# Kernel tuning notes

Hardware: AMD Instinct MI355X
Metric: run time of the kernel (lower is better)

The kernel has to match this reference:

```python
import jax, jax.numpy as jnp
from jax import lax

D_MODEL = 1024
BATCH = 8
SEQ = 2048
DEPTH = 2
DEC_BATCH = 32
DEC_SEQ = 8
PAST_LEN = 8192

HEAD_DIM = 64
POOL_WIDTH = D_MODEL // 4
POOL_WINDOWS = (2, 4, 8, 16)
POOL_GROUP = POOL_WIDTH // len(POOL_WINDOWS)
POOL_HIST = max(POOL_WINDOWS) - 1
ATTN_WIDTH = 3 * D_MODEL // 8
DIL_PAIRS = ((128, 1), (512, 4), (2048, 16))
N_DIL = len(DIL_PAIRS)
ATTN_HEADS = ATTN_WIDTH // HEAD_DIM
HEADS_PER_DIL = ATTN_HEADS // N_DIL
ATTN_OUT = HEADS_PER_DIL * HEAD_DIM
CONV_WIDTH = D_MODEL - POOL_WIDTH - ATTN_WIDTH
CONV_K = 3
ROPE_DIM = HEAD_DIM // 4
ROPE_THETA = 500000.0
D_FF = 4 * D_MODEL
IN_COLS = POOL_WIDTH + 3 * ATTN_WIDTH + 3 * CONV_WIDTH
MIX_OUT = POOL_WIDTH + ATTN_OUT + CONV_WIDTH
EPS = 1e-6
NEG_INF = -1e30


def rmsnorm(x, g):
    xf = x.astype(jnp.float32)
    y = xf * lax.rsqrt(jnp.mean(xf * xf, axis=-1, keepdims=True) + EPS)
    return (y * g.astype(jnp.float32)).astype(x.dtype)


def partial_rope(x, pos):
    half = ROPE_DIM // 2
    inv = jnp.power(jnp.float32(ROPE_THETA), -jnp.arange(half, dtype=jnp.float32) / half)
    ang = pos.astype(jnp.float32)[:, None] * inv[None, :]
    cos = jnp.cos(ang)[:, None, :]
    sin = jnp.sin(ang)[:, None, :]
    xf = x.astype(jnp.float32)
    x1 = xf[..., :half]
    x2 = xf[..., half:ROPE_DIM]
    out = jnp.concatenate([x1 * cos - x2 * sin, x2 * cos + x1 * sin, xf[..., ROPE_DIM:]], axis=-1)
    return out.astype(x.dtype)


def softmax_stats(s):
    m = jnp.max(s, axis=-1, keepdims=True)
    p = jnp.exp(s - m)
    den = jnp.sum(p, axis=-1, keepdims=True)
    return p / den, (m + jnp.log(den))[..., 0]


def pool_mix(u_hist, u_new, pos, pool_w, pool_scale):
    n, t, c = u_new.shape
    u_ext = jnp.concatenate([u_hist, u_new], axis=1).astype(jnp.float32)
    cs = jnp.concatenate([jnp.zeros((n, 1, c), jnp.float32), jnp.cumsum(u_ext, axis=1)], axis=1)
    end = cs[:, POOL_HIST + 1:]
    uf = u_new.astype(jnp.float32)
    outs = []
    for j, w in enumerate(POOL_WINDOWS):
        sl = slice(j * POOL_GROUP, (j + 1) * POOL_GROUP)
        win_sum = end[..., sl] - cs[:, POOL_HIST + 1 - w:POOL_HIST + 1 - w + t, sl]
        cnt = jnp.minimum(pos + 1, w).astype(jnp.float32)[None, :, None]
        outs.append(win_sum / cnt - uf[..., sl])
    d = jnp.stack(outs, axis=2).astype(u_new.dtype)
    y = jnp.einsum("ntgc,gcd->ntgd", d, pool_w).reshape(n, t, POOL_WIDTH)
    return y * pool_scale


def conv_mix(z_hist, z_new, conv_w):
    t = z_new.shape[1]
    z_ext = jnp.concatenate([z_hist, z_new], axis=1)
    return sum(conv_w[i] * z_ext[:, i:i + t] for i in range(CONV_K))


def band_attn(q, k, v, n_back):
    n, l, h, dh = q.shape
    qb_len = n_back
    nb = -(-l // qb_len)
    lp = nb * qb_len
    pad = ((0, 0), (0, lp - l), (0, 0), (0, 0))

    def blocks(a):
        return jnp.pad(a, pad).reshape(n, nb, qb_len, h, dh)

    def with_prev(a):
        prev = jnp.concatenate([jnp.zeros_like(a[:, :1]), a[:, :-1]], axis=1)
        return jnp.concatenate([prev, a], axis=2)

    qb = blocks(q)
    kk = with_prev(blocks(k))
    vv = with_prev(blocks(v))
    s = jnp.einsum("nbqhd,nbkhd->nbhqk", qb, kk, preferred_element_type=jnp.float32) * (HEAD_DIM ** -0.5)
    qi = jnp.arange(qb_len)[:, None]
    ki = jnp.arange(2 * qb_len)[None, :]
    dist = qi + qb_len - ki
    blk = jnp.arange(nb)[:, None, None]
    valid = (dist >= 0) & (dist <= n_back) & (blk * qb_len - qb_len + ki >= 0)
    s = jnp.where(valid[None, :, None], s, NEG_INF)
    p, lse = softmax_stats(s)
    o = jnp.einsum("nbhqk,nbkhd->nbqhd", p, vv.astype(jnp.float32)).reshape(n, lp, h, dh)[:, :l]
    lse = lse.transpose(0, 1, 3, 2).reshape(n, lp, h)[:, :l]
    return o, lse


def dilated_prompt(q, k, v, window, dil):
    b, s, h, dh = q.shape
    m = s // dil

    def to_res(a):
        return a.reshape(b, m, dil, h, dh).transpose(0, 2, 1, 3, 4).reshape(b * dil, m, h, dh)

    o, lse = band_attn(to_res(q), to_res(k), to_res(v), window // dil)
    o = o.reshape(b, dil, m, h, dh).transpose(0, 2, 1, 3, 4).reshape(b, s, h, dh)
    lse = lse.reshape(b, dil, m, h).transpose(0, 2, 1, 3).reshape(b, s, h)
    return o, lse


def dilated_sample(q, k_ext, v_ext, start_pos, window, dil):
    t = q.shape[1]
    n_keys = window // dil + 1
    idx = window + jnp.arange(t)[:, None] - dil * jnp.arange(n_keys)[None, :]
    kg = k_ext[:, idx]
    vg = v_ext[:, idx]
    s = jnp.einsum("nthd,ntjhd->nthj", q, kg, preferred_element_type=jnp.float32) * (HEAD_DIM ** -0.5)
    valid = (start_pos - window + idx) >= 0
    s = jnp.where(valid[None, :, None, :], s, NEG_INF)
    p, lse = softmax_stats(s)
    o = jnp.einsum("nthj,ntjhd->nthd", p, vg.astype(jnp.float32))
    return o, lse


def trunk_layer(x, pos, is_prompt, pool_hist, conv_hist, kv_bufs,
                norm1_g, w_in, q_norm_g, k_norm_g, pool_w, pool_scale, conv_w,
                w_out, norm2_g, w_up, w_down):
    n, t, _ = x.shape
    h = rmsnorm(x, norm1_g)
    proj = jnp.einsum("ntd,dc->ntc", h, w_in)
    cuts = [POOL_WIDTH, POOL_WIDTH + ATTN_WIDTH, POOL_WIDTH + 2 * ATTN_WIDTH, POOL_WIDTH + 3 * ATTN_WIDTH,
            POOL_WIDTH + 3 * ATTN_WIDTH + CONV_WIDTH, POOL_WIDTH + 3 * ATTN_WIDTH + 2 * CONV_WIDTH]
    u, q, k, v, gb, gc, gh = jnp.split(proj, cuts, axis=-1)

    y_pool = pool_mix(pool_hist, u, pos, pool_w, pool_scale)
    new_pool = jnp.concatenate([pool_hist, u], axis=1)[:, -POOL_HIST:]

    q = partial_rope(rmsnorm(q.reshape(n, t, ATTN_HEADS, HEAD_DIM), q_norm_g), pos)
    k = partial_rope(rmsnorm(k.reshape(n, t, ATTN_HEADS, HEAD_DIM), k_norm_g), pos)
    v = v.reshape(n, t, ATTN_HEADS, HEAD_DIM)
    outs, lses, new_kv = [], [], []
    for g, (window, dil) in enumerate(DIL_PAIRS):
        hs = slice(g * HEADS_PER_DIL, (g + 1) * HEADS_PER_DIL)
        qg, kg, vg = q[:, :, hs], k[:, :, hs], v[:, :, hs]
        kv_ext = jnp.concatenate([kv_bufs[g], jnp.stack([kg, vg], axis=2)], axis=1)
        if is_prompt:
            o, lse = dilated_prompt(qg, kg, vg, window, dil)
        else:
            o, lse = dilated_sample(qg, kv_ext[:, :, 0], kv_ext[:, :, 1], pos[0], window, dil)
        outs.append(o)
        lses.append(lse)
        new_kv.append(kv_ext[:, -window:])
    wts = jax.nn.softmax(jnp.stack(lses, axis=0), axis=0)
    y_attn = jnp.sum(wts[..., None] * jnp.stack(outs, axis=0), axis=0)
    y_attn = y_attn.reshape(n, t, ATTN_OUT).astype(x.dtype)

    z = gc * gh
    y_conv = gb * conv_mix(conv_hist, z, conv_w)
    new_conv = jnp.concatenate([conv_hist, z], axis=1)[:, -(CONV_K - 1):]

    mixed = jnp.concatenate([y_pool, y_attn, y_conv], axis=-1)
    x = x + jnp.einsum("ntc,cd->ntd", mixed, w_out)

    hf = jnp.einsum("ntd,df->ntf", rmsnorm(x, norm2_g), w_up)
    x = x + jnp.einsum("ntf,fd->ntd", jnp.square(jax.nn.relu(hf)), w_down)
    return x, new_pool, new_conv, new_kv


def setup_inputs(seed: int = 0) -> dict:
    key = jax.random.key(seed)
    ks = jax.random.split(key, 24)
    f32 = jnp.float32

    def nrm(k, shape, scale):
        return jax.random.normal(k, shape, f32) * scale

    kv_shape = lambda w: (DEPTH, DEC_BATCH, w, 2, HEADS_PER_DIL, HEAD_DIM)
    return {
        "x_prompt": nrm(ks[0], (BATCH, SEQ, D_MODEL), 1.0),
        "x_sample": nrm(ks[1], (DEC_BATCH, DEC_SEQ, D_MODEL), 1.0),
        "state_pool": nrm(ks[2], (DEPTH, DEC_BATCH, POOL_HIST, POOL_WIDTH), 1.0),
        "state_conv": nrm(ks[3], (DEPTH, DEC_BATCH, CONV_K - 1, CONV_WIDTH), 1.0),
        "cache_kv_w128": nrm(ks[4], kv_shape(DIL_PAIRS[0][0]), 1.0),
        "cache_kv_w512": nrm(ks[5], kv_shape(DIL_PAIRS[1][0]), 1.0),
        "cache_kv_w2048": nrm(ks[6], kv_shape(DIL_PAIRS[2][0]), 1.0),
        "norm1_g": 1.0 + nrm(ks[7], (DEPTH, D_MODEL), 0.02),
        "w_in": nrm(ks[8], (DEPTH, D_MODEL, IN_COLS), D_MODEL ** -0.5),
        "q_norm_g": 1.0 + nrm(ks[9], (DEPTH, HEAD_DIM), 0.02),
        "k_norm_g": 1.0 + nrm(ks[10], (DEPTH, HEAD_DIM), 0.02),
        "pool_w": nrm(ks[11], (DEPTH, len(POOL_WINDOWS), POOL_GROUP, POOL_GROUP), POOL_GROUP ** -0.5),
        "pool_scale": 1.0 + nrm(ks[12], (DEPTH, POOL_WIDTH), 0.02),
        "conv_w": nrm(ks[13], (DEPTH, CONV_K, CONV_WIDTH), CONV_K ** -0.5),
        "w_out": nrm(ks[14], (DEPTH, MIX_OUT, D_MODEL), MIX_OUT ** -0.5),
        "norm2_g": 1.0 + nrm(ks[15], (DEPTH, D_MODEL), 0.02),
        "w_up": nrm(ks[16], (DEPTH, D_MODEL, D_FF), D_MODEL ** -0.5),
        "w_down": nrm(ks[17], (DEPTH, D_FF, D_MODEL), D_FF ** -0.5),
    }


def reference(x_prompt, x_sample, state_pool, state_conv, cache_kv_w128, cache_kv_w512, cache_kv_w2048,
              norm1_g, w_in, q_norm_g, k_norm_g, pool_w, pool_scale, conv_w, w_out, norm2_g, w_up, w_down):
    b, s, _ = x_prompt.shape
    pos_p = jnp.arange(s, dtype=jnp.int32)
    pos_s = PAST_LEN + jnp.arange(x_sample.shape[1], dtype=jnp.int32)
    caches = (cache_kv_w128, cache_kv_w512, cache_kv_w2048)
    xp, xs = x_prompt, x_sample
    pool_p, conv_p, kv_p = [], [], [[] for _ in DIL_PAIRS]
    pool_s, conv_s, kv_s = [], [], [[] for _ in DIL_PAIRS]
    for layer in range(DEPTH):
        wts = (norm1_g[layer], w_in[layer], q_norm_g[layer], k_norm_g[layer], pool_w[layer], pool_scale[layer],
               conv_w[layer], w_out[layer], norm2_g[layer], w_up[layer], w_down[layer])
        zero_kv = [jnp.zeros((b, w, 2, HEADS_PER_DIL, HEAD_DIM), xp.dtype) for (w, _) in DIL_PAIRS]
        xp, np_pool, np_conv, np_kv = trunk_layer(
            xp, pos_p, True,
            jnp.zeros((b, POOL_HIST, POOL_WIDTH), xp.dtype),
            jnp.zeros((b, CONV_K - 1, CONV_WIDTH), xp.dtype),
            zero_kv, *wts)
        xs, ns_pool, ns_conv, ns_kv = trunk_layer(
            xs, pos_s, False, state_pool[layer], state_conv[layer],
            [c[layer] for c in caches], *wts)
        pool_p.append(np_pool)
        conv_p.append(np_conv)
        pool_s.append(ns_pool)
        conv_s.append(ns_conv)
        for g in range(N_DIL):
            kv_p[g].append(np_kv[g])
            kv_s[g].append(ns_kv[g])
    return (xp, xs,
            jnp.stack(pool_p), jnp.stack(conv_p),
            jnp.stack(kv_p[0]), jnp.stack(kv_p[1]), jnp.stack(kv_p[2]),
            jnp.stack(pool_s), jnp.stack(conv_s),
            jnp.stack(kv_s[0]), jnp.stack(kv_s[1]), jnp.stack(kv_s[2]))
```

## Files before the change

kernel.hip:

```cpp
#include <hip/hip_runtime.h>
#include <hip/hip_cooperative_groups.h>
#include <cstdio>
namespace cg = cooperative_groups;

typedef unsigned short u16;
using bf16x8 = __attribute__((ext_vector_type(8))) short;
using f32x4 = __attribute__((ext_vector_type(4))) float;
using f32x16 = __attribute__((ext_vector_type(16))) float;

constexpr int NP = 16384, NS = 256, MT = NP + NS;
constexpr int D = 1024, IC = 2560, MC = 768, FF = 4096;
constexpr float EPS = 1e-6f;
constexpr int C_U = 0, C_Q = 256, C_K = 640, C_V = 1024, C_GB = 1408, C_GC = 1792, C_GH = 2176;
constexpr size_t O_YP = 0;
constexpr size_t O_YS = O_YP + (size_t)NP * D;
constexpr size_t O_POOLP = O_YS + (size_t)NS * D;
constexpr size_t O_CONVP = O_POOLP + 2 * 8 * 15 * 256;
constexpr size_t O_KV128P = O_CONVP + 2 * 8 * 2 * 384;
constexpr size_t O_KV512P = O_KV128P + (size_t)2 * 8 * 128 * 256;
constexpr size_t O_KV2048P = O_KV512P + (size_t)2 * 8 * 512 * 256;
constexpr size_t O_POOLS = O_KV2048P + (size_t)2 * 8 * 2048 * 256;
constexpr size_t O_CONVS = O_POOLS + 2 * 32 * 15 * 256;
constexpr size_t O_KV128S = O_CONVS + 2 * 32 * 2 * 384;
constexpr size_t O_KV512S = O_KV128S + (size_t)2 * 32 * 128 * 256;
constexpr size_t O_KV2048S = O_KV512S + (size_t)2 * 32 * 512 * 256;

struct Params {
  const float *x_prompt, *x_sample, *state_pool, *state_conv, *kv_in[3];
  const float *norm1_g, *w_in, *q_norm_g, *k_norm_g, *pool_w, *pool_scale, *conv_w, *w_out, *norm2_g, *w_up, *w_down;
  float* out;
  u16 *wt_in, *wt_out, *wt_up, *wt_down, *pwT;
  u16 *xg, *proj, *mixed, *hf;
  float *sumsq, *opart, *lse, *rope;
  unsigned* bar;
};

extern __shared__ __attribute__((aligned(16))) unsigned char smem[];
typedef __attribute__((address_space(3))) void* LDSP;

__device__ __forceinline__ u16 f2bf(float f) { unsigned u = __float_as_uint(f); u += 0x7fffu + ((u >> 16) & 1u); return (u16)(u >> 16); }
__device__ __forceinline__ float bf2f(u16 h) { return __uint_as_float(((unsigned)h) << 16); }
__device__ __forceinline__ float bfs2f(short h) { return __uint_as_float(((unsigned)(u16)h) << 16); }
__device__ __forceinline__ unsigned pack2(float a, float b) { return (unsigned)f2bf(a) | ((unsigned)f2bf(b) << 16); }
__device__ __forceinline__ int opaque_tid(const int wave_s) {
  int l; asm volatile("v_mbcnt_lo_u32_b32 %0, -1, 0\n\tv_mbcnt_hi_u32_b32 %0, -1, %0" : "=v"(l));
  return wave_s * 64 + l;
}
__device__ __forceinline__ int opaque_lane() {
  int l; asm volatile("v_mbcnt_lo_u32_b32 %0, -1, 0\n\tv_mbcnt_hi_u32_b32 %0, -1, %0" : "=v"(l));
  return l;
}
#define XB_TMO      128
#define XB_XCNT(j)  (256  + 64 * (j))
#define XB_XSUB(j)  (1280 + 64 * (j))
#define XB_XGEN(j)  (2304 + 64 * (j))
#define XB_TOP      3328
#define XB_TOPGEN   3392
// ... 47 lines not shown
  }
  __syncthreads();
}
__device__ __forceinline__ float wave_sum(float v) { for (int o = 32; o; o >>= 1) v += __shfl_xor(v, o); return v; }
__device__ __forceinline__ float wave_max(float v) { for (int o = 32; o; o >>= 1) v = fmaxf(v, __shfl_xor(v, o)); return v; }

constexpr int BM = 256, BK = 64, HALF = 128, NXCD = 8, WGM = 8, HT = HALF * BK;
constexpr int GEMM_LDS = 8 * HT * 2 + 16;

__device__ __forceinline__ int lds_byte(int r, int c) {
  int st = (r >> 4) * 2 + (c >> 5), rr = r & 15, cc = c & 31, ob = rr * 64 + cc * 2;
  return st * 1024 + (ob ^ (((ob >> 9) & 1) << 5));
}
__device__ __forceinline__ int perm32(int rho) { const int n = rho >> 4, i = rho & 15; return 8 * (i >> 2) + 4 * n + (i & 3); }
__device__ __forceinline__ void stage_rc(int b, int& R, int& C) {
  int st = b / 1024, sb = b % 1024, swz = sb ^ (((sb >> 9) & 1) << 5);
  R = (st >> 1) * 16 + swz / 64; C = (st & 1) * 32 + (swz % 64) / 2;
}

struct GemmEpi {
  const float* sumsq_in;
  u16* out_bf; int ldo;
  u16* xh;
  float* out_f;
  float* sumsq_out;
};

template <int MODE, bool ADD_RESID>
__device__ __forceinline__ void epi4(const GemmEpi& e, const f32x4 a, const float rs, const size_t grow, const int col0, float& ssq) {
  if (MODE == 1 || MODE == 3) {
    float v0 = a[0] * rs, v1 = a[1] * rs, v2 = a[2] * rs, v3 = a[3] * rs;
    if (MODE == 3) { v0 = fmaxf(v0, 0.f); v1 = fmaxf(v1, 0.f); v2 = fmaxf(v2, 0.f); v3 = fmaxf(v3, 0.f); v0 *= v0; v1 *= v1; v2 *= v2; v3 *= v3; }
    uint2 o; o.x = pack2(v0, v1); o.y = pack2(v2, v3);
    *(uint2*)(e.out_bf + grow * e.ldo + col0) = o;
  } else {
    float4 x; x.x = a[0]; x.y = a[1]; x.z = a[2]; x.w = a[3];
    if (ADD_RESID) {
      const uint2 r = *(const uint2*)(e.xh + grow * D + col0);
      x.x += __uint_as_float(r.x << 16); x.y += __uint_as_float(r.x & 0xffff0000u); x.z += __uint_as_float(r.y << 16); x.w += __uint_as_float(r.y & 0xffff0000u);
    }
    if (e.out_f) *(float4*)(e.out_f + grow * D + col0) = x;
    else { uint2 ob; ob.x = pack2(x.x, x.y); ob.y = pack2(x.z, x.w); *(uint2*)(e.xh + grow * D + col0) = ob; }
    ssq += x.x * x.x + x.y * x.y + x.z * x.z + x.w * x.w;
  }
}

template <int MODE>
__device__ __forceinline__ void epi8(const GemmEpi& e, const f32x4 a0, const f32x4 a1, const float rs, const size_t grow, const int col8, float& ssq) {
  float v[8] = {a0[0], a0[1], a0[2], a0[3], a1[0], a1[1], a1[2], a1[3]};
  if (MODE == 1 || MODE == 3) {
#pragma unroll
    for (int i = 0; i < 8; ++i) { v[i] *= rs; if (MODE == 3) { v[i] = fmaxf(v[i], 0.f); v[i] *= v[i]; } }
    uint4 o; o.x = pack2(v[0], v[1]); o.y = pack2(v[2], v[3]); o.z = pack2(v[4], v[5]); o.w = pack2(v[6], v[7]);
    *(uint4*)(e.out_bf + grow * e.ldo + col8) = o;
  } else {
    if (e.out_f) { *(float4*)(e.out_f + grow * D + col8) = make_float4(v[0], v[1], v[2], v[3]); *(float4*)(e.out_f + grow * D + col8 + 4) = make_float4(v[4], v[5], v[6], v[7]); }
    else { uint4 o; o.x = pack2(v[0], v[1]); o.y = pack2(v[2], v[3]); o.z = pack2(v[4], v[5]); o.w = pack2(v[6], v[7]); *(uint4*)(e.xh + grow * D + col8) = o; }
#pragma unroll
    for (int i = 0; i < 8; ++i) ssq += v[i] * v[i];
  }
}

template <int MODE>
__device__ __forceinline__ void gemm_phase(const u16* __restrict__ A, const u16* __restrict__ Bt, const int M, const int N, const int K, const GemmEpi e, const int wave_s) {
  u16* shm = (u16*)smem;
#define SA(b, h) (shm + ((b) * 2 + (h)) * HT)
#define SB(b, h) (shm + (4 + (b) * 2 + (h)) * HT)
#define STAGE_(P, RS, br, kt, o0, o1) do { const unsigned _so = (unsigned)(((br) * K + (kt) * BK) * 2); \
    __builtin_amdgcn_raw_ptr_buffer_load_lds(RS, (LDSP)((char*)(P) + tid0 * 16), 16, o0, _so, 0, 0); \
    __builtin_amdgcn_raw_ptr_buffer_load_lds(RS, (LDSP)((char*)(P) + tid0 * 16 + 8192), 16, o1, _so, 0, 0); } while (0)
#define STAGE(P, RS, br, kt) STAGE_(P, RS, br, kt, toff0, toff1)
#define STAGEB(P, RS, br, kt) STAGE_(P, RS, br, kt, toffb0, toffb1)
#define LDA(dst, b, h) for (int m = 0; m < 4; ++m) for (int k = 0; k < 2; ++k) \
    dst[m][k] = *reinterpret_cast<const bf16x8*>((char*)SA(b, h) + lds_byte(wr * 64 + m * 16 + fr, k * 32 + fq * 8))
#define LDB(dst, b, h) for (int n = 0; n < 2; ++n) for (int k = 0; k < 2; ++k) \
    dst[n][k] = *reinterpret_cast<const bf16x8*>((char*)SB(b, h) + lds_byte(wc * 32 + n * 16 + fr, k * 32 + fq * 8))
#define MMA(ai, bj, At, Bt_) do { __builtin_amdgcn_s_setprio(1); \
    for (int m = 0; m < 4; ++m) for (int n = 0; n < 2; ++n) for (int k = 0; k < 2; ++k) \
      acc[ai][bj][m][n] = __builtin_amdgcn_mfma_f32_16x16x32_bf16(Bt_[n][k], At[m][k], acc[ai][bj][m][n], 0, 0, 0); \
    __builtin_amdgcn_s_setprio(0); } while (0)
#define WAIT_V(n) asm volatile("s_waitcnt vmcnt(" #n ")" ::: "memory")
#define WAIT_L(n) asm volatile("s_waitcnt lgkmcnt(" #n ")" ::: "memory")
#define BAR __builtin_amdgcn_s_barrier()
#define SCHED __builtin_amdgcn_sched_barrier(0)
#define DECODE(tt_, brow_, bcol_) do { int wgid = (tt_); \
    { int q = nwg / NXCD, r = nwg % NXCD, xcd = wgid % NXCD, off = wgid / NXCD; \
      wgid = (xcd < r ? xcd * (q + 1) : r * (q + 1) + (xcd - r) * q) + off; } \
// ... 49 lines not shown
      STAGEB(SB(0, 1), rsB, bcol + HALF, t + 2);
      WAIT_V(6); BAR; MMA(1, 1, At, B1); BAR;
      LDB(B0, 1, 0); SCHED; LDA(At, 1, 0); STAGE(SA(0, 1), rsA, brow + HALF, t + 2);
      WAIT_L(8); BAR; WAIT_L(0); MMA(0, 0, At, B0); BAR; SCHED;
      LDB(B1, 1, 1); STAGEB(SB(1, 0), rsB, bcol, t + 3);
      BAR; WAIT_L(0); MMA(0, 1, At, B1); BAR;
      LDA(At, 1, 1); STAGE(SA(1, 0), rsA, brow, t + 3);
      BAR; WAIT_L(0); MMA(1, 0, At, B0); BAR; SCHED;
      STAGEB(SB(1, 1), rsB, bcol + HALF, t + 3);
      WAIT_V(6); BAR; MMA(1, 1, At, B1); BAR;
    }
    { LDB(B0, 0, 0); LDA(At, 0, 0); STAGE(SA(1, 1), rsA, brow + HALF, nt - 1);
      BAR; WAIT_L(0); MMA(0, 0, At, B0); BAR;
      LDB(B1, 0, 1); BAR; WAIT_L(0); MMA(0, 1, At, B1); BAR;
      LDA(At, 0, 1); WAIT_V(4); BAR; WAIT_L(0); MMA(1, 0, At, B0); MMA(1, 1, At, B1); BAR; }
    { LDB(B0, 1, 0); LDA(At, 1, 0); WAIT_V(2); BAR; WAIT_L(0); MMA(0, 0, At, B0); BAR;
      LDB(B1, 1, 1); WAIT_V(0); BAR; WAIT_L(0); MMA(0, 1, At, B1); BAR;
      LDA(At, 1, 1); BAR; WAIT_L(0); MMA(1, 0, At, B0); MMA(1, 1, At, B1); BAR; }
    if (wr == 0) BAR;
    const int erow = brow, ecol = bcol;
    tt += gridDim.x;
    if (tt < nwg) { DECODE(tt, brow, bcol); STAGE7(brow, bcol); }
    SCHED;
    {
      const int tid1 = opaque_tid(wave_s);
      const int wr = (tid1 >> 6) >> 2, wc = (tid1 >> 6) & 3, fr = tid1 & 15, fq = (tid1 & 63) >> 4;
      float rsv[2][4];
#pragma unroll
      for (int ai = 0; ai < 2; ++ai)
#pragma unroll
        for (int m = 0; m < 4; ++m) {
          rsv[ai][m] = 0.f;
          if (MODE == 1 || MODE == 3) rsv[ai][m] = e.sumsq_in[(size_t)erow + ai * HALF + wr * 64 + m * 16 + fr];
        }
#pragma unroll
      for (int ai = 0; ai < 2; ++ai)
#pragma unroll
        for (int m = 0; m < 4; ++m) {
          const int lrow = ai * HALF + wr * 64 + m * 16 + fr;
          const size_t grow = (size_t)erow + lrow;
          float rs = 0.f, ssq = 0.f;
          if (MODE == 1 || MODE == 3) rs = rsqrtf(rsv[ai][m] * (1.0f / 1024.0f) + EPS);
#pragma unroll
          for (int bj = 0; bj < 2; ++bj)
            epi8<MODE>(e, acc[ai][bj][m][0], acc[ai][bj][m][1], rs, grow, ecol + bj * HALF + wc * 32 + fq * 8, ssq);
          if (MODE == 2 && e.sumsq_out) {
            ssq += __shfl_xor(ssq, 16); ssq += __shfl_xor(ssq, 32);
            if (fq == 0) atomicAdd(e.sumsq_out + grow, ssq);
          }
          SCHED;
        }
    }
    if (tt < nwg) ACC_INIT(brow, bcol);
    WAIT_V(16);
  }
  WAIT_V(0);
#undef SA
#undef SB
#undef STAGE
#undef STAGEB
#undef STAGE_
#undef LDA
#undef LDB
#undef MMA
}

#define MFMA32(a, b, c) __builtin_amdgcn_mfma_f32_32x32x16_bf16((a), (b), (c), 0, 0, 0)

template <int MODE>
__device__ __forceinline__ void sample_gemm(const u16* __restrict__ A, const u16* __restrict__ Bt, const int N, const int K, const GemmEpi e, const int wave_s, const int b0, const int nb) {
  const int bi = (int)blockIdx.x - b0;
  if (bi < 0 || bi >= nb) return;
  const int tid = opaque_tid(wave_s);
  const int lane = tid & 63, wid = tid >> 6;
  const int i = lane & 31, h = lane >> 5;
  const int ntask = 8 * (N / 32);
  const int ks = K / 8;
// ... 17 lines not shown
    __syncthreads();
    if (tid < 256) {
      const int row = tid >> 3, c4 = (tid & 7) * 4;
      f32x4 s4; s4[0] = 0.f; s4[1] = 0.f; s4[2] = 0.f; s4[3] = 0.f;
#pragma unroll
      for (int w = 0; w < 8; ++w) {
        const float4 v = *(const float4*)(red + (w * 32 + row) * 36 + c4);
        s4[0] += v.x; s4[1] += v.y; s4[2] += v.z; s4[3] += v.w;
      }
      const int srow = r0 + row, col0 = c0 + c4;
      const size_t grow = (size_t)NP + srow;
      float rs = 0.f, ssq = 0.f;
      if (MODE == 1 || MODE == 3) rs = rsqrtf(e.sumsq_in[grow] * (1.0f / 1024.0f) + EPS);
      epi4<MODE, true>(e, s4, rs, grow, col0, ssq);
      if (MODE == 2 && e.sumsq_out) {
        ssq += __shfl_xor(ssq, 1); ssq += __shfl_xor(ssq, 2); ssq += __shfl_xor(ssq, 4);
        if ((tid & 7) == 0) atomicAdd(e.sumsq_out + grow, ssq);
      }
    }
    __syncthreads();
  }
}

__device__ __forceinline__ void kv_shift_copy(const Params& p, const int l, const int b0, const int nb, const int tid) {
  const int bi = (int)blockIdx.x - b0;
  if (bi < 0 || bi >= nb) return;
  const size_t gt = (size_t)bi * 512 + tid, ntd = (size_t)nb * 512;
#pragma unroll
  for (int g = 0; g < 3; ++g) {
    const int W = 128 << (2 * g);
    const size_t n4 = (size_t)32 * W * 64;
    const size_t oo = (g == 0) ? O_KV128S : (g == 1) ? O_KV512S : O_KV2048S;
    const f32x4* src = (const f32x4*)p.kv_in[g] + (size_t)l * n4;
    f32x4* dst = (f32x4*)(p.out + oo) + (size_t)l * n4;
    const unsigned per = (unsigned)W * 64u, lim = (unsigned)(W - 8) * 64u;
    for (size_t i = gt; i < n4; i += ntd) {
      if (((unsigned)i % per) < lim) __builtin_nontemporal_store(__builtin_nontemporal_load(src + i + 512), dst + i);
    }
  }
}

__device__ __forceinline__ void tr_tile(const float* __restrict__ src, u16* __restrict__ dst, int K, int N, int k0, int n0, const int tid, const float* __restrict__ gain) {
  float* lt = (float*)smem;
  { const int kk = tid >> 4, n4 = tid & 15;
#pragma unroll
    for (int i = 0; i < 2; ++i) {
      const int k = kk + i * 32;
      const float4 v = *(const float4*)(src + (size_t)(k0 + k) * N + n0 + n4 * 4);
      float* d = lt + k * 65 + n4 * 4;
      d[0] = v.x; d[1] = v.y; d[2] = v.z; d[3] = v.w;
    } }
  __syncthreads();
  { const int n = tid >> 3, k8 = tid & 7;
    float f[8];
#pragma unroll
    for (int i = 0; i < 8; ++i) f[i] = lt[(k8 * 8 + i) * 65 + n] * (gain ? gain[k0 + k8 * 8 + i] : 1.0f);
    uint4 o; o.x = pack2(f[0], f[1]); o.y = pack2(f[2], f[3]); o.z = pack2(f[4], f[5]); o.w = pack2(f[6], f[7]);
    *(uint4*)(dst + (size_t)(n0 + n) * K + k0 + k8 * 8) = o; }
  __syncthreads();
}
// ... 82 lines not shown
#pragma unroll
  for (int s = 0; s < 4; ++s) {
    const float4 g0 = *(const float4*)(gain + 16 * s + 8 * h), g1 = *(const float4*)(gain + 16 * s + 8 * h + 4);
    f[s][0] *= inv * g0.x; f[s][1] *= inv * g0.y; f[s][2] *= inv * g0.z; f[s][3] *= inv * g0.w;
    f[s][4] *= inv * g1.x; f[s][5] *= inv * g1.y; f[s][6] *= inv * g1.z; f[s][7] *= inv * g1.w;
  }
  {
    const float4 c0 = *(const float4*)(ropep), c1 = *(const float4*)(ropep + 4), s0 = *(const float4*)(ropep + 8), s1 = *(const float4*)(ropep + 12);
    const float cs[8] = {c0.x, c0.y, c0.z, c0.w, c1.x, c1.y, c1.z, c1.w};
    const float sn[8] = {s0.x, s0.y, s0.z, s0.w, s1.x, s1.y, s1.z, s1.w};
#pragma unroll
    for (int j = 0; j < 8; ++j) {
      const float other = __shfl_xor(f[0][j], 32);
      f[0][j] = (h == 0) ? (f[0][j] * cs[j] - other * sn[j]) : (f[0][j] * cs[j] + other * sn[j]);
    }
  }
#pragma unroll
  for (int s = 0; s < 4; ++s)
#pragma unroll
    for (int j = 0; j < 8; ++j) out[s][j] = (short)f2bf(f[s][j] * scale);
}

template <bool SAMPLE>
__device__ __forceinline__ void attn_task(const Params& p, const int layer, const int task, const int lane_unused) {
  const int lane = opaque_lane();
  int g, hslot, b, r, tile, nq;
  if (!SAMPLE) {
    const int c = task & 63; int tmp = task >> 6; g = tmp % 3; tmp /= 3; hslot = tmp & 1; b = tmp >> 1;
    const int tpc = 64 >> (2 * g);
    r = c / tpc; tile = c % tpc; nq = 32;
  } else {
    b = task / 26; const int rem = task % 26; hslot = rem / 13; const int c = rem % 13;
    if (c == 0) { g = 0; r = 0; nq = 8; } else if (c < 5) { g = 1; r = c - 1; nq = 2; } else { g = 2; r = c - 5; nq = 1; }
    tile = 4;
  }
  const int dl = 1 << (2 * g);
  const int W = 128 << (2 * g);
  const int m0 = tile * 32;
  const int head = 2 * g + hslot;
  const u16* projb = SAMPLE ? p.proj + (size_t)(NP + b * 8) * IC : p.proj + (size_t)b * 2048 * IC;
  const int ropeb = SAMPLE ? 2048 : 0;
  const float* cache = SAMPLE ? ((g == 0) ? p.kv_in[0] : (g == 1) ? p.kv_in[1] : p.kv_in[2]) + (size_t)(layer * 32 + b) * W * 256 + hslot * 64 : nullptr;
  const int qi = lane & 31, h = lane >> 5;
  int tq;
  if (SAMPLE) tq = r + dl * (qi < nq ? qi : 0); else tq = (m0 + qi) * dl + r;
  bf16x8 qf[4];
  load_qk(projb + (size_t)tq * IC + C_Q + head * 64, p.rope + (ropeb + tq) * 16, p.q_norm_g + layer * 64, 0.125f, qf, h);
// ... 26 lines not shown
#pragma unroll
  for (int kt = 0; kt < 5; ++kt)
#pragma unroll
    for (int rr = 0; rr < 16; ++rr) {
      const int keyrow = (rr & 3) + 8 * (rr >> 2) + 4 * h;
      const int dist = 128 - 32 * kt + qi - keyrow;
      const bool valid = (kt >= kt_lo) && dist >= 0 && dist <= 128;
      const float s = valid ? sacc[kt][rr] : -1e30f;
      sacc[kt][rr] = s;
      mx = fmaxf(mx, s);
    }
  mx = fmaxf(mx, __shfl_xor(mx, 32));
  float sum = 0.f;
#pragma unroll
  for (int kt = 0; kt < 5; ++kt)
#pragma unroll
    for (int rr = 0; rr < 16; ++rr) {
      const float s = sacc[kt][rr];
      const float ex = (s > -1e29f) ? __expf(s - mx) : 0.f;
      sacc[kt][rr] = ex;
      sum += ex;
    }
  sum += __shfl_xor(sum, 32);
  f32x16 oacc[2];
#pragma unroll
  for (int i = 0; i < 16; ++i) { oacc[0][i] = 0.f; oacc[1][i] = 0.f; }
#pragma unroll
  for (int kt = 0; kt < 5; ++kt) {
    if (kt >= kt_lo) {
#pragma unroll
      for (int s2 = 0; s2 < 2; ++s2) {
        bf16x8 pf;
#pragma unroll
        for (int j = 0; j < 8; ++j) pf[j] = (short)f2bf(sacc[kt][8 * s2 + j]);
        bf16x8 v0, v1;
#pragma unroll
        for (int j = 0; j < 8; ++j) {
          const int kr = 16 * s2 + 8 * (j >> 2) + 4 * h + (j & 3);
          if (SAMPLE && kt < 4) {
            const float* vp = cache + (size_t)(r + dl * (32 * kt + kr)) * 256 + 128 + qi;
            v0[j] = (short)f2bf(vp[0]); v1[j] = (short)f2bf(vp[32]);
          } else {
            int tk;
            if (SAMPLE) tk = r + dl * (kr < nq ? kr : 0); else tk = (m0 - 128 + 32 * kt + kr) * dl + r;
            const u16* vp = projb + (size_t)tk * IC + C_V + head * 64 + qi;
            v0[j] = (short)vp[0]; v1[j] = (short)vp[32];
          }
        }
        oacc[0] = MFMA32(v0, pf, oacc[0]);
        oacc[1] = MFMA32(v1, pf, oacc[1]);
      }
    }
  }
  const float isum = 1.0f / sum;
  const size_t rowq = SAMPLE ? (size_t)NP + b * 8 + tq : (size_t)b * 2048 + tq;
  if (!SAMPLE || qi < nq) {
    float* op = p.opart + ((size_t)g * MT + rowq) * 128 + hslot * 64;
#pragma unroll
    for (int db = 0; db < 2; ++db)
#pragma unroll
      for (int i4 = 0; i4 < 4; ++i4) {
        float4 o; o.x = oacc[db][4 * i4] * isum; o.y = oacc[db][4 * i4 + 1] * isum; o.z = oacc[db][4 * i4 + 2] * isum; o.w = oacc[db][4 * i4 + 3] * isum;
        *(float4*)(op + db * 32 + 8 * i4 + 4 * h) = o;
      }
    if (h == 0) p.lse[((size_t)g * MT + rowq) * 2 + hslot] = mx + __logf(sum);
  }
}

__device__ __forceinline__ void kv_row_task(const Params& p, const int l, const int row, const int lane) {
  const int hl = lane < 48 ? lane : 47;
  const int head = hl >> 3, c8 = hl & 7;
  int b, t, ridx;
  const bool prompt = row < NP;
// ... 21 lines not shown
  const int W = 128 << (2 * g);
  float* dst = nullptr;
  if (prompt) {
    const int r = t - (2048 - W);
    const size_t base = (g == 0) ? O_KV128P : (g == 1) ? O_KV512P : O_KV2048P;
    if (r >= 0) dst = p.out + base + ((size_t)(l * 8 + b) * W + r) * 256 + hh * 64 + c8 * 8;
  } else {
    const int r = W - 8 + t;
    const size_t base = (g == 0) ? O_KV128S : (g == 1) ? O_KV512S : O_KV2048S;
    dst = p.out + base + ((size_t)(l * 32 + b) * W + r) * 256 + hh * 64 + c8 * 8;
  }
  if (dst && lane < 48) {
    *(float4*)(dst) = make_float4(f[0], f[1], f[2], f[3]);
    *(float4*)(dst + 4) = make_float4(f[4], f[5], f[6], f[7]);
    *(float4*)(dst + 128) = make_float4(bfs2f(vr[0]), bfs2f(vr[1]), bfs2f(vr[2]), bfs2f(vr[3]));
    *(float4*)(dst + 132) = make_float4(bfs2f(vr[4]), bfs2f(vr[5]), bfs2f(vr[6]), bfs2f(vr[7]));
  }
}

__device__ __forceinline__ void phaseA(const Params& p, const int l, const int wave_s) {
  const int tid = opaque_tid(wave_s);
  const int lane = tid & 63, wid = tid >> 6;
  const int gw = blockIdx.x * 8 + wid, nw = gridDim.x * 8;
  for (int task = gw; task < 832 + 3072; task += nw) { if (task < 832) attn_task<true>(p, l, task, lane); else attn_task<false>(p, l, task - 832, lane); }
  for (int row = nw - 1 - gw; row < MT; row += nw) kv_row_task(p, l, row, lane);
}

template <int GRP>
__device__ __forceinline__ void pool_task(const Params& p, const int l, const int task, const int lane) {
  const int tile = task >> 2; constexpr int grp = GRP;
  const int qi = lane & 31, h = lane >> 5;
  const int row = tile * 32 + qi;
  constexpr int w = 2 << GRP;
  const bool prompt = row < NP;
  int n, t; float cnt;
  if (prompt) { n = row >> 11; t = row & 2047; cnt = (float)min(t + 1, w); } else { n = (row - NP) >> 3; t = (row - NP) & 7; cnt = (float)w; }
  const float icnt = 1.0f / cnt;
  f32x16 acc[2];
#pragma unroll
  for (int i = 0; i < 16; ++i) { acc[0][i] = 0.f; acc[1][i] = 0.f; }
  const u16* pw = p.pwT + (size_t)(l * 4 + grp) * 4096;
#pragma unroll
  for (int s = 0; s < 4; ++s) {
    const int c0 = grp * 64 + 16 * s + 8 * h;
    float sum[8], own[8];
#pragma unroll
    for (int j = 0; j < 8; ++j) { sum[j] = 0.f; own[j] = 0.f; }
// ... 99 lines not shown
#pragma unroll
    for (int g = 0; g < 3; ++g) {
      const float* op = p.opart + ((size_t)g * MT + row) * 128 + hslot * 64 + d0;
      const float4 a = *(const float4*)op, bb = *(const float4*)(op + 4);
      const float ww = wg[g] * iw;
      y[0] += ww * a.x; y[1] += ww * a.y; y[2] += ww * a.z; y[3] += ww * a.w; y[4] += ww * bb.x; y[5] += ww * bb.y; y[6] += ww * bb.z; y[7] += ww * bb.w;
    }
    uint4 o; o.x = pack2(y[0], y[1]); o.y = pack2(y[2], y[3]); o.z = pack2(y[4], y[5]); o.w = pack2(y[6], y[7]);
    *(uint4*)(p.mixed + (size_t)row * MC + 256 + hslot * 64 + d0) = o;
  }
  for (size_t idx = gt; idx < (size_t)8 * 15 * 256; idx += ntd) {
    const int c = (int)(idx & 255); const int bi = (int)(idx >> 8); const int i = bi % 15, b = bi / 15;
    p.out[O_POOLP + (size_t)l * 8 * 15 * 256 + idx] = bf2f(p.proj[((size_t)b * 2048 + 2033 + i) * IC + C_U + c]);
  }
  for (size_t idx = gt; idx < (size_t)32 * 15 * 256; idx += ntd) {
    const int c = (int)(idx & 255); const int bi = (int)(idx >> 8); const int i = bi % 15, n = bi / 15;
    float v;
    if (i < 7) v = p.state_pool[((size_t)(l * 32 + n) * 15 + 8 + i) * 256 + c];
    else v = bf2f(p.proj[((size_t)NP + n * 8 + (i - 7)) * IC + C_U + c]);
    p.out[O_POOLS + (size_t)l * 32 * 15 * 256 + idx] = v;
  }
}

#ifndef REPM
#define REPM 0
#endif
#define NREP(k) (1 + ((REPM >> (k)) & 1))
typedef const __attribute__((address_space(4))) Params* CP;
#if defined(__HIP_DEVICE_COMPILE__)
#define LOAD_PARAMS() CP pp_ = (CP)__builtin_amdgcn_kernarg_segment_ptr(); asm volatile("" : "+s"(pp_)); const Params p = *pp_
#else
#define LOAD_PARAMS() const Params& p = p_unused
#endif
__global__ void __launch_bounds__(512, 2) mega(const Params p_unused, const int ph_lo, const int ph_hi) {
  const int wave_s = __builtin_amdgcn_readfirstlane((int)(threadIdx.x >> 6));
  if (ph_hi == -12345) cg::this_grid().sync();
  {
    LOAD_PARAMS();
    if (opaque_tid(wave_s) == 0) {
      volatile __attribute__((address_space(3))) unsigned* st = (volatile __attribute__((address_space(3))) unsigned*)(smem + BAR_LDS_OFF);
      st[0] = 0u; st[1] = 0u;
      (void)xb_add(&p.bar[XB_XCNT(xb_xcc_id())], 1u);
    }
    __syncthreads();
  }
  int ph = 0;
#define IN_PH() (ph_lo <= ph && ph < ph_hi)
#define SEAM() do { if (ph_lo <= ph && ph + 1 < ph_hi) { LOAD_PARAMS(); grid_bar(p.bar, wave_s); } ++ph; } while (0)
  if (IN_PH()) for (int rep = 0; rep < NREP(0); ++rep) { LOAD_PARAMS(); phase0(p, wave_s); }
  SEAM();
#pragma unroll 1
  for (int l = 0; l < 2; ++l) {
    if (IN_PH()) for (int rep = 0; rep < NREP(1); ++rep) {
      LOAD_PARAMS();
      GemmEpi e{}; e.sumsq_in = p.sumsq + (size_t)(2 * l) * MT; e.out_bf = p.proj; e.ldo = IC;
      gemm_phase<1>(p.xg, p.wt_in + (size_t)l * IC * D, NP, IC, D, e, wave_s);
      { const int G = gridDim.x, first = (64 * (IC / 256)) % G;
        const int b0 = first ? first : 0, nb = G - b0;
        kv_shift_copy(p, l, b0, nb, opaque_tid(wave_s));
        sample_gemm<1>(p.xg, p.wt_in + (size_t)l * IC * D, IC, D, e, wave_s, b0, nb); }
    }
    SEAM();
    if (IN_PH()) for (int rep = 0; rep < NREP(2); ++rep) { LOAD_PARAMS(); phaseA(p, l, wave_s); }
    SEAM();
    if (IN_PH()) for (int rep = 0; rep < NREP(3); ++rep) { LOAD_PARAMS(); phaseB(p, l, wave_s); }
    SEAM();
    if (IN_PH()) for (int rep = 0; rep < NREP(4); ++rep) {
      LOAD_PARAMS();
      GemmEpi e{};
      e.xh = p.xg; e.out_f = nullptr; e.sumsq_out = p.sumsq + (size_t)(2 * l + 1) * MT;
      gemm_phase<2>(p.mixed, p.wt_out + (size_t)l * D * MC, NP, D, MC, e, wave_s);
      sample_gemm<2>(p.mixed, p.wt_out + (size_t)l * D * MC, D, MC, e, wave_s, 0, gridDim.x);
    }
    SEAM();
    if (IN_PH()) for (int rep = 0; rep < NREP(5); ++rep) {
      LOAD_PARAMS();
      GemmEpi e{}; e.sumsq_in = p.sumsq + (size_t)(2 * l + 1) * MT; e.out_bf = p.hf; e.ldo = FF;
      gemm_phase<3>(p.xg, p.wt_up + (size_t)l * FF * D, NP, FF, D, e, wave_s);
      sample_gemm<3>(p.xg, p.wt_up + (size_t)l * FF * D, FF, D, e, wave_s, 0, gridDim.x);
    }
    SEAM();
    if (IN_PH()) for (int rep = 0; rep < NREP(6); ++rep) {
      LOAD_PARAMS();
      GemmEpi e{};
      e.xh = p.xg;
      if (l == 0) { e.out_f = nullptr; e.sumsq_out = p.sumsq + (size_t)2 * MT; } else { e.out_f = p.out; e.sumsq_out = nullptr; }
      gemm_phase<2>(p.hf, p.wt_down + (size_t)l * D * FF, NP, D, FF, e, wave_s);
      sample_gemm<2>(p.hf, p.wt_down + (size_t)l * D * FF, D, FF, e, wave_s, 0, gridDim.x);
    }
    SEAM();
  }
}

extern "C" void kernel_launch(void* const* d_in, const int* in_sizes, int n_in, void* d_out, int out_size, void* d_ws, size_t ws_size, hipStream_t stream) {
  static int grid_blocks = 0;
  if (!grid_blocks) {
    int dev = 0, cus = 0, per_cu = 0;
    hipGetDevice(&dev);
    hipDeviceGetAttribute(&cus, hipDeviceAttributeMultiprocessorCount, dev);
    hipFuncSetAttribute((const void*)mega, hipFuncAttributeMaxDynamicSharedMemorySize, GEMM_LDS);
    hipOccupancyMaxActiveBlocksPerMultiprocessor(&per_cu, (const void*)mega, 512, GEMM_LDS);
    if (per_cu < 1) { fprintf(stderr, "occupancy query returned %d\n", per_cu); per_cu = 1; }
    grid_blocks = cus * 1;
  }
  Params p{};
  p.x_prompt = (const float*)d_in[0]; p.x_sample = (const float*)d_in[1]; p.state_pool = (const float*)d_in[2]; p.state_conv = (const float*)d_in[3];
  p.kv_in[0] = (const float*)d_in[4]; p.kv_in[1] = (const float*)d_in[5]; p.kv_in[2] = (const float*)d_in[6];
  p.norm1_g = (const float*)d_in[7]; p.w_in = (const float*)d_in[8]; p.q_norm_g = (const float*)d_in[9]; p.k_norm_g = (const float*)d_in[10];
  p.pool_w = (const float*)d_in[11]; p.pool_scale = (const float*)d_in[12]; p.conv_w = (const float*)d_in[13]; p.w_out = (const float*)d_in[14];
  p.norm2_g = (const float*)d_in[15]; p.w_up = (const float*)d_in[16]; p.w_down = (const float*)d_in[17];
  p.out = (float*)d_out;
  unsigned char* w = (unsigned char*)d_ws; size_t off = 0;
  auto carve = [&](size_t bytes) { unsigned char* r = w + off; off += (bytes + 255) & ~(size_t)255; return r; };
  p.bar = (unsigned*)carve(XCD_BAR_WORDS * 4);
  p.wt_in = (u16*)carve((size_t)2 * IC * D * 2);
  p.wt_out = (u16*)carve((size_t)2 * D * MC * 2);
  p.wt_up = (u16*)carve((size_t)2 * FF * D * 2);
  p.wt_down = (u16*)carve((size_t)2 * D * FF * 2);
  p.pwT = (u16*)carve((size_t)2 * 4 * 4096 * 2);
  p.xg = (u16*)carve((size_t)MT * D * 2);
  p.mixed = (u16*)carve((size_t)MT * MC * 2);
  p.sumsq = (float*)carve((size_t)4 * MT * 4);
  p.lse = (float*)carve((size_t)3 * MT * 2 * 4);
  p.rope = (float*)carve((size_t)2056 * 16 * 4);
  p.hf = (u16*)carve((size_t)MT * FF * 2);
  p.proj = p.hf;
  p.opart = (float*)((unsigned char*)p.hf + (((size_t)MT * IC * 2 + 255) & ~(size_t)255));
  if (off > ws_size) { fprintf(stderr, "workspace too small: need %zu have %zu\n", off, ws_size); return; }
  (void)hipMemsetAsync(p.bar, 0, XCD_BAR_WORDS * 4, stream);
  int lo = 0, hi = 13;
  void* args[] = {(void*)&p, (void*)&lo, (void*)&hi};
  hipError_t e = hipLaunchCooperativeKernel((const void*)mega, dim3(grid_blocks), dim3(512), args, GEMM_LDS, stream);
  if (e != hipSuccess) fprintf(stderr, "cooperative launch failed: %s (grid %d)\n", hipGetErrorString(e), grid_blocks);
}
```

Baseline: 1.353 ms.

## Add 64-tile sample GEMM, LDS-staged V loads, batched kv copy, probe scaffolding

Replaces the decode-sample GEMM for the input and up projections with a new 64x64-tile variant that splits K across two wave halves and reduces the halves through LDS. The attention PV step now stages V tiles into per-wave LDS and precomputes bf16 P fragments, instead of issuing scattered per-element global loads. The kv shift copy is restructured to issue 8 loads before its stores. The change also adds scratch buffers and dry-run/PROBEV paths so repeated phase runs do not overwrite real outputs during timing experiments. These paths cost extra workspace memory and make the code harder to follow.

```diff
diff --git a/kernel.hip b/kernel.hip
--- a/kernel.hip
+++ b/kernel.hip
@@ -33,6 +33,7 @@
   u16 *xg, *proj, *mixed, *hf;
   float *sumsq, *opart, *lse, *rope;
   unsigned* bar;
+  u16* scr16; float* scrss; float* scrf;
 };
 
 extern __shared__ __attribute__((aligned(16))) unsigned char smem[];
@@ -126,6 +127,7 @@
   const float* sumsq_in;
   u16* out_bf; int ldo;
   u16* xh;
+  u16* xh_out;
   float* out_f;
   float* sumsq_out;
 };
@@ -144,7 +146,7 @@
       x.x += __uint_as_float(r.x << 16); x.y += __uint_as_float(r.x & 0xffff0000u); x.z += __uint_as_float(r.y << 16); x.w += __uint_as_float(r.y & 0xffff0000u);
     }
     if (e.out_f) *(float4*)(e.out_f + grow * D + col0) = x;
-    else { uint2 ob; ob.x = pack2(x.x, x.y); ob.y = pack2(x.z, x.w); *(uint2*)(e.xh + grow * D + col0) = ob; }
+    else { uint2 ob; ob.x = pack2(x.x, x.y); ob.y = pack2(x.z, x.w); *(uint2*)(e.xh_out + grow * D + col0) = ob; }
     ssq += x.x * x.x + x.y * x.y + x.z * x.z + x.w * x.w;
   }
 }
@@ -159,14 +161,14 @@
     *(uint4*)(e.out_bf + grow * e.ldo + col8) = o;
   } else {
     if (e.out_f) { *(float4*)(e.out_f + grow * D + col8) = make_float4(v[0], v[1], v[2], v[3]); *(float4*)(e.out_f + grow * D + col8 + 4) = make_float4(v[4], v[5], v[6], v[7]); }
-    else { uint4 o; o.x = pack2(v[0], v[1]); o.y = pack2(v[2], v[3]); o.z = pack2(v[4], v[5]); o.w = pack2(v[6], v[7]); *(uint4*)(e.xh + grow * D + col8) = o; }
+    else { uint4 o; o.x = pack2(v[0], v[1]); o.y = pack2(v[2], v[3]); o.z = pack2(v[4], v[5]); o.w = pack2(v[6], v[7]); *(uint4*)(e.xh_out + grow * D + col8) = o; }
 #pragma unroll
     for (int i = 0; i < 8; ++i) ssq += v[i] * v[i];
   }
 }
 
 template <int MODE>
-__device__ __forceinline__ void gemm_phase(const u16* __restrict__ A, const u16* __restrict__ Bt, const int M, const int N, const int K, const GemmEpi e, const int wave_s) {
+__device__ __forceinline__ void gemm_phase(const u16* __restrict__ A, const u16* __restrict__ Bt, const int M, const int N, const int K, const GemmEpi e, const int wave_s, const int dry = 0) {
   u16* shm = (u16*)smem;
 #define SA(b, h) (shm + ((b) * 2 + (h)) * HT)
 #define SB(b, h) (shm + (4 + (b) * 2 + (h)) * HT)
@@ -262,7 +264,7 @@
     tt += gridDim.x;
     if (tt < nwg) { DECODE(tt, brow, bcol); STAGE7(brow, bcol); }
     SCHED;
-    {
+    if (!dry) {
       const int tid1 = opaque_tid(wave_s);
       const int wr = (tid1 >> 6) >> 2, wc = (tid1 >> 6) & 3, fr = tid1 & 15, fq = (tid1 & 63) >> 4;
       float rsv[2][4];
@@ -292,7 +294,7 @@
         }
     }
     if (tt < nwg) ACC_INIT(brow, bcol);
-    WAIT_V(16);
+    if (dry) WAIT_V(0); else WAIT_V(16);
   }
   WAIT_V(0);
 #undef SA
@@ -356,6 +358,50 @@
   }
 }
 
+template <int MODE>
+__device__ __forceinline__ void sample_gemm64(const u16* __restrict__ A, const u16* __restrict__ Bt, const int N, const int K, const GemmEpi e, const int wave_s, const bool reverse) {
+  const int tid = opaque_tid(wave_s);
+  const int lane = tid & 63, wid = tid >> 6;
+  const int i = lane & 31, h = lane >> 5;
+  const int ri = wid & 1, ci = (wid >> 1) & 1, kh = wid >> 2;
+  const int ntask = 4 * (N / 64);
+  const int kspan = K / 2;
+  float* red = (float*)smem;
+  const int G = gridDim.x;
+  for (int id = reverse ? G - 1 - (int)blockIdx.x : (int)blockIdx.x; id < ntask; id += G) {
+    const int r0 = (id & 3) * 64 + ri * 32, c0 = (id >> 2) * 64 + ci * 32;
+    const u16* ap = A + (size_t)(NP + r0 + i) * K + kh * kspan + 8 * h;
+    const u16* bp = Bt + (size_t)(c0 + i) * K + kh * kspan + 8 * h;
+    f32x16 acc;
+#pragma unroll
+    for (int q = 0; q < 16; ++q) acc[q] = 0.f;
+#pragma unroll 16
+    for (int k = 0; k < kspan; k += 16) {
+      const bf16x8 a = *(const bf16x8*)(ap + k);
+      const bf16x8 b = *(const bf16x8*)(bp + k);
+      acc = MFMA32(b, a, acc);
+    }
+    float* rb = red + ((wid & 3) * 32 + i) * 36 + 4 * h;
+    if (kh == 1) {
+#pragma unroll
+      for (int q = 0; q < 4; ++q) *(float4*)(rb + 8 * q) = make_float4(acc[4 * q], acc[4 * q + 1], acc[4 * q + 2], acc[4 * q + 3]);
+    }
+    __syncthreads();
+    if (kh == 0) {
+      const size_t grow = (size_t)NP + r0 + i;
+      const float rs = rsqrtf(e.sumsq_in[grow] * (1.0f / 1024.0f) + EPS);
+      float ssq = 0.f;
+#pragma unroll
+      for (int q = 0; q < 4; ++q) {
+        const float4 o = *(const float4*)(rb + 8 * q);
+        f32x4 a4; a4[0] = acc[4 * q] + o.x; a4[1] = acc[4 * q + 1] + o.y; a4[2] = acc[4 * q + 2] + o.z; a4[3] = acc[4 * q + 3] + o.w;
+        epi4<MODE, false>(e, a4, rs, grow, c0 + 8 * q + 4 * h, ssq);
+      }
+    }
+    __syncthreads();
+  }
+}
+
 __device__ __forceinline__ void kv_shift_copy(const Params& p, const int l, const int b0, const int nb, const int tid) {
   const int bi = (int)blockIdx.x - b0;
   if (bi < 0 || bi >= nb) return;
@@ -368,8 +414,19 @@
     const f32x4* src = (const f32x4*)p.kv_in[g] + (size_t)l * n4;
     f32x4* dst = (f32x4*)(p.out + oo) + (size_t)l * n4;
     const unsigned per = (unsigned)W * 64u, lim = (unsigned)(W - 8) * 64u;
-    for (size_t i = gt; i < n4; i += ntd) {
-      if (((unsigned)i % per) < lim) __builtin_nontemporal_store(__builtin_nontemporal_load(src + i + 512), dst + i);
+    for (size_t i0 = gt; i0 < n4; i0 += ntd * 8) {
+      f32x4 v[8];
+#pragma unroll
+      for (int k = 0; k < 8; ++k) {
+        const size_t i = i0 + (size_t)k * ntd;
+        v[k] = (f32x4){0.f, 0.f, 0.f, 0.f};
+        if (i < n4 && ((unsigned)i % per) < lim) v[k] = __builtin_nontemporal_load(src + i + 512);
+      }
+#pragma unroll
+      for (int k = 0; k < 8; ++k) {
+        const size_t i = i0 + (size_t)k * ntd;
+        if (i < n4 && ((unsigned)i % per) < lim) __builtin_nontemporal_store(v[k], dst + i);
+      }
     }
   }
 }
@@ -498,7 +555,7 @@
 }
 
 template <bool SAMPLE>
-__device__ __forceinline__ void attn_task(const Params& p, const int layer, const int task, const int lane_unused) {
+__device__ __forceinline__ void attn_task(const Params& p, const int layer, const int task, const int wid) {
   const int lane = opaque_lane();
   int g, hslot, b, r, tile, nq;
   if (!SAMPLE) {
@@ -571,33 +628,47 @@
       sum += ex;
     }
   sum += __shfl_xor(sum, 32);
+  bf16x8 pfa[5][2];
+#pragma unroll
+  for (int kt = 0; kt < 5; ++kt)
+#pragma unroll
+    for (int s2 = 0; s2 < 2; ++s2)
+#pragma unroll
+      for (int j = 0; j < 8; ++j) pfa[kt][s2][j] = (short)f2bf(sacc[kt][8 * s2 + j]);
   f32x16 oacc[2];
 #pragma unroll
   for (int i = 0; i < 16; ++i) { oacc[0][i] = 0.f; oacc[1][i] = 0.f; }
+  u16* vt = (u16*)(smem + wid * 16384);
+  const int srow = lane >> 1, shf = (lane & 1) * 32;
 #pragma unroll
   for (int kt = 0; kt < 5; ++kt) {
     if (kt >= kt_lo) {
+      u16* vb = vt + (kt & 1) * (32 * 72);
+      if (SAMPLE && kt < 4) {
+        const float* vp = cache + (size_t)(r + dl * (32 * kt + srow)) * 256 + 128 + shf;
+#pragma unroll
+        for (int c = 0; c < 4; ++c) {
+          const float4 x0 = *(const float4*)(vp + 8 * c), x1 = *(const float4*)(vp + 8 * c + 4);
+          uint4 o; o.x = pack2(x0.x, x0.y); o.y = pack2(x0.z, x0.w); o.z = pack2(x1.x, x1.y); o.w = pack2(x1.z, x1.w);
+          *(uint4*)(vb + srow * 72 + shf + 8 * c) = o;
+        }
+      } else {
+        int tk;
+        if (SAMPLE) tk = r + dl * (srow < nq ? srow : 0); else tk = (m0 - 128 + 32 * kt + srow) * dl + r;
+        const u16* vp = projb + (size_t)tk * IC + C_V + head * 64 + shf;
+#pragma unroll
+        for (int c = 0; c < 4; ++c) *(uint4*)(vb + srow * 72 + shf + 8 * c) = *(const uint4*)(vp + 8 * c);
+      }
 #pragma unroll
       for (int s2 = 0; s2 < 2; ++s2) {
-        bf16x8 pf;
-#pragma unroll
-        for (int j = 0; j < 8; ++j) pf[j] = (short)f2bf(sacc[kt][8 * s2 + j]);
         bf16x8 v0, v1;
 #pragma unroll
         for (int j = 0; j < 8; ++j) {
           const int kr = 16 * s2 + 8 * (j >> 2) + 4 * h + (j & 3);
-          if (SAMPLE && kt < 4) {
-            const float* vp = cache + (size_t)(r + dl * (32 * kt + kr)) * 256 + 128 + qi;
-            v0[j] = (short)f2bf(vp[0]); v1[j] = (short)f2bf(vp[32]);
-          } else {
-            int tk;
-            if (SAMPLE) tk = r + dl * (kr < nq ? kr : 0); else tk = (m0 - 128 + 32 * kt + kr) * dl + r;
-            const u16* vp = projb + (size_t)tk * IC + C_V + head * 64 + qi;
-            v0[j] = (short)vp[0]; v1[j] = (short)vp[32];
-          }
+          v0[j] = (short)vb[kr * 72 + qi]; v1[j] = (short)vb[kr * 72 + qi + 32];
         }
-        oacc[0] = MFMA32(v0, pf, oacc[0]);
-        oacc[1] = MFMA32(v1, pf, oacc[1]);
+        oacc[0] = MFMA32(v0, pfa[kt][s2], oacc[0]);
+        oacc[1] = MFMA32(v1, pfa[kt][s2], oacc[1]);
       }
     }
   }
@@ -665,7 +736,7 @@
   const int tid = opaque_tid(wave_s);
   const int lane = tid & 63, wid = tid >> 6;
   const int gw = blockIdx.x * 8 + wid, nw = gridDim.x * 8;
-  for (int task = gw; task < 832 + 3072; task += nw) { if (task < 832) attn_task<true>(p, l, task, lane); else attn_task<false>(p, l, task - 832, lane); }
+  for (int task = gw; task < 832 + 3072; task += nw) { if (task < 832) attn_task<true>(p, l, task, wid); else attn_task<false>(p, l, task - 832, wid); }
   for (int row = nw - 1 - gw; row < MT; row += nw) kv_row_task(p, l, row, lane);
 }
 
@@ -811,6 +882,9 @@
   }
 }
 
+#ifndef PROBEV
+#define PROBEV 0
+#endif
 #ifndef REPM
 #define REPM 0
 #endif
@@ -847,7 +921,7 @@
       { const int G = gridDim.x, first = (64 * (IC / 256)) % G;
         const int b0 = first ? first : 0, nb = G - b0;
         kv_shift_copy(p, l, b0, nb, opaque_tid(wave_s));
-        sample_gemm<1>(p.xg, p.wt_in + (size_t)l * IC * D, IC, D, e, wave_s, b0, nb); }
+        sample_gemm64<1>(p.xg, p.wt_in + (size_t)l * IC * D, IC, D, e, wave_s, true); }
     }
     SEAM();
     if (IN_PH()) for (int rep = 0; rep < NREP(2); ++rep) { LOAD_PARAMS(); phaseA(p, l, wave_s); }
@@ -857,24 +931,26 @@
     if (IN_PH()) for (int rep = 0; rep < NREP(4); ++rep) {
       LOAD_PARAMS();
       GemmEpi e{};
-      e.xh = p.xg; e.out_f = nullptr; e.sumsq_out = p.sumsq + (size_t)(2 * l + 1) * MT;
-      gemm_phase<2>(p.mixed, p.wt_out + (size_t)l * D * MC, NP, D, MC, e, wave_s);
+      const bool last = (rep == NREP(4) - 1);
+      e.xh = p.xg; e.xh_out = last ? p.xg : p.scr16; e.out_f = nullptr; e.sumsq_out = last ? p.sumsq + (size_t)(2 * l + 1) * MT : p.scrss;
+      gemm_phase<2>(p.mixed, p.wt_out + (size_t)l * D * MC, NP, D, MC, e, wave_s, 0);
       sample_gemm<2>(p.mixed, p.wt_out + (size_t)l * D * MC, D, MC, e, wave_s, 0, gridDim.x);
     }
     SEAM();
     if (IN_PH()) for (int rep = 0; rep < NREP(5); ++rep) {
       LOAD_PARAMS();
       GemmEpi e{}; e.sumsq_in = p.sumsq + (size_t)(2 * l + 1) * MT; e.out_bf = p.hf; e.ldo = FF;
-      gemm_phase<3>(p.xg, p.wt_up + (size_t)l * FF * D, NP, FF, D, e, wave_s);
-      sample_gemm<3>(p.xg, p.wt_up + (size_t)l * FF * D, FF, D, e, wave_s, 0, gridDim.x);
+      gemm_phase<3>(p.xg, p.wt_up + (size_t)l * FF * D, NP, FF, D, e, wave_s, (rep && (PROBEV & 1)) ? 1 : 0);
+      if (!(rep && (PROBEV & 2))) sample_gemm64<3>(p.xg, p.wt_up + (size_t)l * FF * D, FF, D, e, wave_s, false);
     }
     SEAM();
     if (IN_PH()) for (int rep = 0; rep < NREP(6); ++rep) {
       LOAD_PARAMS();
       GemmEpi e{};
-      e.xh = p.xg;
-      if (l == 0) { e.out_f = nullptr; e.sumsq_out = p.sumsq + (size_t)2 * MT; } else { e.out_f = p.out; e.sumsq_out = nullptr; }
-      gemm_phase<2>(p.hf, p.wt_down + (size_t)l * D * FF, NP, D, FF, e, wave_s);
+      const bool last = (rep == NREP(6) - 1);
+      e.xh = p.xg; e.xh_out = last ? p.xg : p.scr16;
+      if (l == 0) { e.out_f = nullptr; e.sumsq_out = last ? p.sumsq + (size_t)2 * MT : p.scrss; } else { e.out_f = last ? p.out : p.scrf; e.sumsq_out = nullptr; }
+      gemm_phase<2>(p.hf, p.wt_down + (size_t)l * D * FF, NP, D, FF, e, wave_s, 0);
       sample_gemm<2>(p.hf, p.wt_down + (size_t)l * D * FF, D, FF, e, wave_s, 0, gridDim.x);
     }
     SEAM();
@@ -912,6 +988,7 @@
   p.sumsq = (float*)carve((size_t)4 * MT * 4);
   p.lse = (float*)carve((size_t)3 * MT * 2 * 4);
   p.rope = (float*)carve((size_t)2056 * 16 * 4);
+  p.scr16 = (u16*)carve((size_t)MT * D * 2); p.scrss = (float*)carve((size_t)MT * 4); p.scrf = (float*)carve((size_t)MT * D * 4);
   p.hf = (u16*)carve((size_t)MT * FF * 2);
   p.proj = p.hf;
   p.opart = (float*)((unsigned char*)p.hf + (((size_t)MT * IC * 2 + 255) & ~(size_t)255));
```

After: 1.294 ms. 4.4% less time.
